# Kernel tuning notes

Hardware: AMD Instinct MI355X
Metric: run time of the kernel (lower is better)

## Reference

```python
"""Hybrid decoder layer with parallel head groups (Hymba-style), DEPTH layers plus a final RMSNorm.

Each layer does the following:
  h = RMSNorm(x)
  [q | k | v | z_attn | u_ssm | z_ssm] = h @ W_in            (one combined input projection)
  attention head group: MoBA block-sparse causal attention with rotary q/k (8 heads x 64)
  SSM channel groups  : S5 complex-diagonal MIMO SSM (32 groups x 16 ch, 64 complex states each) + GLU
  each branch output is multiplied by SiLU(its gate path)
  x = x + concat([attn, ssm]) @ W_out                         (one output projection)
Finally the output is RMSNorm(x).

Inputs:  x (BATCH, SEQ, D_MODEL) float32, plus per-layer parameters stacked on a leading DEPTH axis.
Output:  (BATCH, SEQ, D_MODEL).
"""
import math
import jax
import jax.numpy as jnp
from jax import lax

D_MODEL = 1024
BATCH = 8
SEQ = 2048
DEPTH = 1

HEAD_DIM = 64
ATTN_HEADS = D_MODEL // 128
ATTN_WIDTH = ATTN_HEADS * HEAD_DIM
MOBA_BLOCK = 256
MOBA_TOP_K = 3
QUERY_CHUNK = 32
ROPE_THETA = 10000.0
SSM_GROUP_DIM = 16
SSM_GROUPS = D_MODEL // 32
SSM_WIDTH = SSM_GROUPS * SSM_GROUP_DIM
SSM_STATE = 64
DT_MIN = 1e-3
DT_MAX = 1e-1
MIX_WIDTH = ATTN_WIDTH + SSM_WIDTH
IN_PROJ_WIDTH = 4 * ATTN_WIDTH + 2 * SSM_WIDTH
NORM_EPS = 1e-6
NEG_INF = -1e30


def rms_norm(x, g):
    xf = x.astype(jnp.float32)
    y = xf * lax.rsqrt(jnp.mean(xf * xf, axis=-1, keepdims=True) + NORM_EPS)
    return (y * g.astype(jnp.float32)).astype(x.dtype)


def rotary(t):
    L, dh = t.shape[2], t.shape[3]
    half = dh // 2
    inv_freq = 1.0 / (ROPE_THETA ** (jnp.arange(half, dtype=jnp.float32) / half))
    ang = jnp.arange(L, dtype=jnp.float32)[:, None] * inv_freq[None, :]
    cos, sin = jnp.cos(ang), jnp.sin(ang)
    tf = t.astype(jnp.float32)
    t1, t2 = tf[..., :half], tf[..., half:]
    out = jnp.concatenate([t1 * cos - t2 * sin, t2 * cos + t1 * sin], axis=-1)
    return out.astype(t.dtype)


def moba_attention(q, k, v):
    """Causal MoBA attention. q,k,v: (B, H, L, dh) with rotary applied. Returns (B, H, L, dh).
    Each query keeps its own block (causal inside) plus the top-min(3, #fully-past blocks)
    past blocks ranked by q . mean_k(block); the selected blocks' keys/values are gathered."""
    Bsz, H, L, dh = q.shape
    nb = -(-L // MOBA_BLOCK)
    pad = nb * MOBA_BLOCK - L
    kb = jnp.pad(k, ((0, 0), (0, 0), (0, pad), (0, 0))).reshape(Bsz, H, nb, MOBA_BLOCK, dh)
    vb = jnp.pad(v, ((0, 0), (0, 0), (0, pad), (0, 0))).reshape(Bsz, H, nb, MOBA_BLOCK, dh)
    k_mean = jnp.mean(kb.astype(jnp.float32), axis=3)
    n_sel = min(MOBA_TOP_K, nb - 1)
    scale = 1.0 / math.sqrt(dh)
    n_chunks = L // QUERY_CHUNK
    q_chunks = q.reshape(Bsz, H, n_chunks, QUERY_CHUNK, dh).transpose(2, 0, 1, 3, 4)
    b_idx = jnp.arange(Bsz)[:, None, None, None]
    h_idx = jnp.arange(H)[None, :, None, None]

    def chunk_fn(args):
        ci, qc = args
        start = ci * QUERY_CHUNK
        q_pos = start + jnp.arange(QUERY_CHUNK)
        own = start // MOBA_BLOCK
        k_own = lax.dynamic_index_in_dim(kb, own, axis=2, keepdims=False)
        v_own = lax.dynamic_index_in_dim(vb, own, axis=2, keepdims=False)
        key_pos = own * MOBA_BLOCK + jnp.arange(MOBA_BLOCK)
        s_own = jnp.einsum('bhqd,bhkd->bhqk', qc, k_own).astype(jnp.float32) * scale
        s_own = jnp.where(key_pos[None, :] <= q_pos[:, None], s_own, NEG_INF)
        if n_sel == 0:
            p_own = jax.nn.softmax(s_own, axis=-1).astype(v.dtype)
            return jnp.einsum('bhqk,bhkd->bhqd', p_own, v_own)
        gate = jnp.einsum('bhqd,bhnd->bhqn', qc.astype(jnp.float32), k_mean)
        gate = jnp.where(jnp.arange(nb) < own, gate, NEG_INF)
        _, idx = lax.top_k(gate, n_sel)
        valid = jnp.arange(n_sel) < own
        k_sel = kb[b_idx, h_idx, idx]
        v_sel = vb[b_idx, h_idx, idx]
        s_sel = jnp.einsum('bhqd,bhqnkd->bhqnk', qc, k_sel).astype(jnp.float32) * scale
        s_sel = jnp.where(valid[:, None], s_sel, NEG_INF)
        s_all = jnp.concatenate([s_sel.reshape(Bsz, H, QUERY_CHUNK, n_sel * MOBA_BLOCK), s_own], axis=-1)
        p = jax.nn.softmax(s_all, axis=-1).astype(v.dtype)
        p_sel = p[..., : n_sel * MOBA_BLOCK].reshape(Bsz, H, QUERY_CHUNK, n_sel, MOBA_BLOCK)
        p_own = p[..., n_sel * MOBA_BLOCK:]
        return (jnp.einsum('bhqnk,bhqnkd->bhqd', p_sel, v_sel)
                + jnp.einsum('bhqk,bhkd->bhqd', p_own, v_own))

    out = lax.map(chunk_fn, (jnp.arange(n_chunks), q_chunks))
    return out.transpose(1, 2, 0, 3, 4).reshape(Bsz, H, L, dh)


def s5_branch(u, lam_re, lam_im, b_re, b_im, c_re, c_im, d_skip, log_dt, w_glu, b_glu):
    """S5 MIMO diagonal SSM over channel groups. u: (B, L, SSM_WIDTH) -> (B, L, SSM_WIDTH)."""
    Bsz, L, _ = u.shape
    uf = u.astype(jnp.float32).reshape(Bsz, L, SSM_GROUPS, SSM_GROUP_DIM)
    lam = lax.complex(lam_re.astype(jnp.float32), lam_im.astype(jnp.float32))
    dt = jnp.exp(log_dt.astype(jnp.float32))[:, None]
    lam_bar = jnp.exp(lam * dt)
    b_mat = lax.complex(b_re.astype(jnp.float32), b_im.astype(jnp.float32))
    b_bar = ((lam_bar - 1.0) / lam)[..., None] * b_mat
    bu = jnp.einsum('blgh,gph->blgp', uf.astype(jnp.complex64), b_bar)
    a = jnp.broadcast_to(lam_bar, (L, SSM_GROUPS, SSM_STATE))[None]

    def combine(e1, e2):
        a1, s1 = e1
        a2, s2 = e2
        return a1 * a2, a2 * s1 + s2

    _, xs = lax.associative_scan(combine, (a, bu), axis=1)
    y = (jnp.einsum('blgp,ghp->blgh', jnp.real(xs), c_re.astype(jnp.float32))
         - jnp.einsum('blgp,ghp->blgh', jnp.imag(xs), c_im.astype(jnp.float32))
         + d_skip.astype(jnp.float32) * uf)
    y = jax.nn.gelu(y.reshape(Bsz, L, SSM_WIDTH))
    y = y * jax.nn.sigmoid(y @ w_glu.astype(jnp.float32) + b_glu.astype(jnp.float32))
    return y.astype(u.dtype)


def setup_inputs(seed: int = 0) -> dict:
    key = jax.random.key(seed)
    ks = jax.random.split(key, 16)
    f32 = jnp.float32
    G, P, Hg = SSM_GROUPS, SSM_STATE, SSM_GROUP_DIM
    x = jax.random.normal(ks[0], (BATCH, SEQ, D_MODEL), f32)
    norm_gain = 1.0 + 0.01 * jax.random.normal(ks[1], (DEPTH, D_MODEL), f32)
    w_in = jax.random.normal(ks[2], (DEPTH, D_MODEL, IN_PROJ_WIDTH), f32) * D_MODEL ** -0.5
    w_out = jax.random.normal(ks[3], (DEPTH, MIX_WIDTH, D_MODEL), f32) * MIX_WIDTH ** -0.5
    lam_re = -0.5 + 0.01 * jax.random.normal(ks[4], (DEPTH, G, P), f32)
    lam_im = (jnp.pi * jnp.arange(P, dtype=f32))[None, None, :] + 0.01 * jax.random.normal(ks[5], (DEPTH, G, P), f32)
    b_re = jax.random.normal(ks[6], (DEPTH, G, P, Hg), f32) * (2.0 * Hg) ** -0.5
    b_im = jax.random.normal(ks[7], (DEPTH, G, P, Hg), f32) * (2.0 * Hg) ** -0.5
    c_re = jax.random.normal(ks[8], (DEPTH, G, Hg, P), f32) * (2.0 * P) ** -0.5
    c_im = jax.random.normal(ks[9], (DEPTH, G, Hg, P), f32) * (2.0 * P) ** -0.5
    d_skip = jax.random.normal(ks[10], (DEPTH, G, Hg), f32)
    log_dt = jax.random.uniform(ks[11], (DEPTH, G), f32, minval=math.log(DT_MIN), maxval=math.log(DT_MAX))
    w_glu = jax.random.normal(ks[12], (DEPTH, SSM_WIDTH, SSM_WIDTH), f32) * SSM_WIDTH ** -0.5
    b_glu = 0.01 * jax.random.normal(ks[13], (DEPTH, SSM_WIDTH), f32)
    final_gain = 1.0 + 0.01 * jax.random.normal(ks[14], (D_MODEL,), f32)
    return {"x": x, "norm_gain": norm_gain, "w_in": w_in, "w_out": w_out,
            "lam_re": lam_re, "lam_im": lam_im, "b_re": b_re, "b_im": b_im,
            "c_re": c_re, "c_im": c_im, "d_skip": d_skip, "log_dt": log_dt,
            "w_glu": w_glu, "b_glu": b_glu, "final_gain": final_gain}


def reference(x, norm_gain, w_in, w_out, lam_re, lam_im, b_re, b_im, c_re, c_im,
              d_skip, log_dt, w_glu, b_glu, final_gain):
    Bsz, L, _ = x.shape
    A, S = ATTN_WIDTH, SSM_WIDTH

    def to_heads(t):
        return t.reshape(Bsz, L, ATTN_HEADS, HEAD_DIM).transpose(0, 2, 1, 3)

    for layer in range(DEPTH):
        h = rms_norm(x, norm_gain[layer])
        proj = jnp.einsum('bld,de->ble', h, w_in[layer])
        q, k, v, z_attn, u_ssm, z_ssm = jnp.split(
            proj, [A, 2 * A, 3 * A, 4 * A, 4 * A + S], axis=-1)
        o_attn = moba_attention(rotary(to_heads(q)), rotary(to_heads(k)), to_heads(v))
        o_attn = o_attn.transpose(0, 2, 1, 3).reshape(Bsz, L, A) * jax.nn.silu(z_attn)
        o_ssm = s5_branch(u_ssm, lam_re[layer], lam_im[layer], b_re[layer], b_im[layer],
                          c_re[layer], c_im[layer], d_skip[layer], log_dt[layer],
                          w_glu[layer], b_glu[layer]) * jax.nn.silu(z_ssm)
        mixed = jnp.concatenate([o_attn, o_ssm], axis=-1)
        x = x + jnp.einsum('ble,ed->bld', mixed, w_out[layer])
    return rms_norm(x, final_gain)
```

## Files before the change

### kernel.hip

```cpp
#include <hip/hip_runtime.h>
#include <hip/hip_cooperative_groups.h>
#include <cstdio>
#include <cstdint>
namespace cg = cooperative_groups;

#ifndef ONLY_PH
#define ONLY_PH -1
#endif
#define PH_ON(x) (ONLY_PH < 0 || ONLY_PH == (x))
#ifndef N_LAUNCH
#define N_LAUNCH 1
#endif

#define LAS __attribute__((address_space(3)))
typedef unsigned short bf16_t;
typedef short bf16x8 __attribute__((ext_vector_type(8)));
typedef float f32x4 __attribute__((ext_vector_type(4)));
typedef float f32x16 __attribute__((ext_vector_type(16)));
typedef unsigned u32x2 __attribute__((ext_vector_type(2)));
typedef unsigned u32x4 __attribute__((ext_vector_type(4)));

constexpr int NTOK = 16384, DM = 1024, SEQ = 2048, NPROJ = 3072;
constexpr int NPH = 8;
constexpr size_t MBy = 1u << 20;
// ... 57 lines not shown
struct XcdBarrier { unsigned* bar; unsigned x; volatile LAS unsigned* st; };
__device__ __forceinline__ XcdBarrier xcd_barrier_post(unsigned* bar, volatile LAS unsigned* st) {
    XcdBarrier b; b.bar = bar; b.x = xb_xcc_id(); b.st = st;
    if (threadIdx.x == 0) (void)xb_add(&bar[XB_XCNT(b.x)], 1u);
    return b;
}
__device__ __forceinline__ void xcd_barrier_complete(unsigned* bar, unsigned x, unsigned& nloc, unsigned& nx) {
    const unsigned G = 256u;
    unsigned sum, cnt, mine, sp = 0u;
    for (;;) {
        sum = 0u; cnt = 0u; mine = 0u;
#pragma unroll
        for (unsigned j = 0; j < 16; ++j) { const unsigned c = xb_ld(&bar[XB_XCNT(j)]); sum += c; cnt += (c > 0u) ? 1u : 0u; mine = (j == x) ? c : mine; }
        if (sum == G) break;
        __builtin_amdgcn_s_sleep(1);
        if ((++sp & 255u) == 0u) { if (xb_ld(&bar[XB_TMO])) break; if (sp > XB_SPIN_CAP) { atomicAdd(&bar[XB_TMO], 1u); break; } }
    }
    nloc = mine > 0u ? mine : 1u; nx = cnt > 0u ? cnt : 1u;
}
__device__ __forceinline__ void xcd_barrier(const XcdBarrier& b) {
    asm volatile("s_waitcnt vmcnt(0)" ::: "memory");
    __syncthreads();
    if (threadIdx.x == 0) {
        unsigned* bar = b.bar;
        __builtin_amdgcn_s_waitcnt(0);
        unsigned nloc = b.st[0], nx = b.st[1];
        if (nloc == 0u) { xcd_barrier_complete(bar, b.x, nloc, nx); b.st[0] = nloc; b.st[1] = nx; }
        const unsigned old = xb_add(&bar[XB_XSUB(b.x)], 1u);
        const unsigned gen = old / nloc;
        if (old + 1u == (gen + 1u) * nloc) {
            __builtin_amdgcn_fence(__ATOMIC_RELEASE, "agent");
            asm volatile("s_waitcnt vmcnt(0)" ::: "memory");
            const unsigned og = xb_add(&bar[XB_TOP], 1u);
            const unsigned tg = og / nx;
            if (og + 1u == (tg + 1u) * nx) xb_add(&bar[XB_TOPGEN], 1u);
            else XB_SPIN(xb_ld(&bar[XB_TOPGEN]) == tg, bar);
            __builtin_amdgcn_fence(__ATOMIC_ACQUIRE, "agent");
            xb_add(&bar[XB_XGEN(b.x)], 1u);
            asm volatile("s_waitcnt vmcnt(0)" ::: "memory");
        } else {
            XB_SPIN(xb_ld(&bar[XB_XGEN(b.x)]) == gen, bar);
            __builtin_amdgcn_fence(__ATOMIC_ACQUIRE, "agent");
            asm volatile("s_waitcnt vmcnt(0)" ::: "memory");
        }
    }
    __syncthreads();
}

namespace pg8 {
constexpr int BM = 256, BK = 64, HALF = 128, HTB = HALF * BK * 2, STAGE_BYTES = 8 * HTB, NXCD = 8, WGM = 8;
__device__ __forceinline__ int lds_byte(int r, int c) { const int st = (r >> 4) * 2 + (c >> 5), rr = r & 15, cc = c & 31, ob = rr * 64 + cc * 2; return st * 1024 + (ob ^ (((ob >> 9) & 1) << 5)); }
__device__ __forceinline__ void stage_rc(int b, int& R, int& C) { const int st = b / 1024, sb = b % 1024, swz = sb ^ (((sb >> 9) & 1) << 5); R = (st >> 1) * 16 + swz / 64; C = (st & 1) * 32 + (swz % 64) / 2; }
struct Unit { int pm, pn; };
struct Gemm { const bf16_t* A; const bf16_t* Bt; int lda, ldb, K; };

struct StaticOrder {
    int nM, nN, nwg, G, c;
    __device__ void init(int M, int N, int G_, int c_) { nM = M / BM; nN = N / BM; nwg = nM * nN; G = G_; c = c_; }
    __device__ bool next(int i, Unit& u) const {
        const long L = (long)i * G + c; if (L >= nwg) return false;
        int wgid = (int)L; { const int q = nwg / NXCD, r = nwg % NXCD, xcd = wgid % NXCD, off = wgid / NXCD; wgid = (xcd < r ? xcd * (q + 1) : r * (q + 1) + (xcd - r) * q) + off; }
        const int nig = WGM * nN, gid = wgid / nig, fm = gid * WGM, gsz = (nM - fm) < WGM ? (nM - fm) : WGM;
        u.pm = fm + ((wgid % nig) % gsz); u.pn = (wgid % nig) / gsz; return true;
    }
};
struct GroupOrder {
    int G, c;
    __device__ bool next(int i, Unit& u) const { const int L = i * G + c; if (L >= 128) return false; u.pm = L; u.pn = L >> 2; return true; }
};

struct OneUnit {
    int pm, pn;
    __device__ bool next(int i, Unit& u) const { if (i) return false; u.pm = pm; u.pn = pn; return true; }
};

template <bool AFTER = false, bool ALIGN_EPI = true, bool SP2 = true, class Epi, class Sched>
__device__ __forceinline__ void gemm_phase(LAS unsigned char* lds, const Gemm g, const Sched& S, const Epi& E) {
    const int tid = threadIdx.x, wid = __builtin_amdgcn_readfirstlane(tid >> 6), lane = tid & 63, wr = wid >> 2, wc = wid & 3, fr = lane & 15, fq = lane >> 4;
    const int K = g.K, nt = K / BK;
    unsigned voffA[2], voffB[2];
#pragma unroll
    for (int i = 0; i < 2; ++i) { int R, C; stage_rc(tid * 16 + i * 8192, R, C); voffA[i] = (unsigned)(R * g.lda + C) * 2u; voffB[i] = (unsigned)(R * g.ldb + C) * 2u; }
    const size_t kstep = (size_t)(BK * 2);
    const size_t hstepA = (size_t)HALF * g.lda * 2, hstepB = (size_t)HALF * g.ldb * 2;
    const size_t tstepA = 2 * hstepA, tstepB = 2 * hstepB;
    const unsigned ldsw = (unsigned)wid * 1024u;
    const int aoff = lds_byte(wr * 64 + fr, fq * 8), boff = lds_byte(wc * 32 + fr, fq * 8);
#define PG8_SA(b, h) (((b) * 2 + (h)) * HTB)
#define PG8_SB(b, h) ((4 + (b) * 2 + (h)) * HTB)
#define PG8_STAGE(bufoff, gbase, voff) do { _Pragma("unroll") for (int _i = 0; _i < 2; ++_i) \
        __builtin_amdgcn_global_load_lds((const unsigned*)((const char*)(gbase) + (voff)[_i]), (LAS unsigned*)(lds + (bufoff) + ldsw + _i * 8192), 16, 0, 0); } while (0)
#define PG8_LDA(dst, b, h) do { _Pragma("unroll") for (int m = 0; m < 4; ++m) _Pragma("unroll") for (int k = 0; k < 2; ++k) dst[m][k] = *(const LAS bf16x8*)(lds + PG8_SA(b, h) + aoff + m * 2048 + k * 1024); } while (0)
#define PG8_LDB(dst, b, h) do { _Pragma("unroll") for (int n = 0; n < 2; ++n) _Pragma("unroll") for (int k = 0; k < 2; ++k) dst[n][k] = *(const LAS bf16x8*)(lds + PG8_SB(b, h) + boff + n * 2048 + k * 1024); } while (0)
#define PG8_MMA(ai, bj, At, Bt) do { __builtin_amdgcn_s_setprio(1); _Pragma("unroll") for (int m = 0; m < 4; ++m) _Pragma("unroll") for (int n = 0; n < 2; ++n) _Pragma("unroll") for (int k = 0; k < 2; ++k) \
        acc[ai][bj][m][n] = __builtin_amdgcn_mfma_f32_16x16x32_bf16(Bt[n][k], At[m][k], acc[ai][bj][m][n], 0, 0, 0); __builtin_amdgcn_s_setprio(0); } while (0)
#define PG8_WAIT_V(n) asm volatile("s_waitcnt vmcnt(" #n ")" ::: "memory")
#define PG8_WAIT_L(n) asm volatile("s_waitcnt lgkmcnt(" #n ")" ::: "memory")
#define PG8_BAR __builtin_amdgcn_s_barrier()
#define PG8_SCHED __builtin_amdgcn_sched_barrier(0)
    Unit cur, nxt; int ui = 0;
    if (!S.next(0, cur)) return;
    f32x4 acc[2][2][4][2];
#pragma unroll
    for (int a = 0; a < 2; ++a)
#pragma unroll
        for (int b = 0; b < 2; ++b)
#pragma unroll
            for (int m = 0; m < 4; ++m)
#pragma unroll
                for (int n = 0; n < 2; ++n) acc[a][b][m][n] = (f32x4){0.f, 0.f, 0.f, 0.f};
    bf16x8 At[4][2], B0[2][2], B1[2][2];
    const char* cA = (const char*)g.A + (size_t)cur.pm * tstepA; const char* cB = (const char*)g.Bt + (size_t)cur.pn * tstepB;
    if constexpr (SP2) {
        PG8_STAGE(PG8_SB(0, 0), cB, voffB); PG8_STAGE(PG8_SB(0, 1), cB + hstepB, voffB); PG8_STAGE(PG8_SA(0, 0), cA, voffA); PG8_STAGE(PG8_SA(0, 1), cA + hstepA, voffA);
        if (wr == 1) PG8_BAR;
        PG8_WAIT_V(2); PG8_BAR;
        PG8_STAGE(PG8_SB(1, 0), cB + kstep, voffB); PG8_STAGE(PG8_SA(1, 0), cA + kstep, voffA); PG8_STAGE(PG8_SB(1, 1), cB + hstepB + kstep, voffB);
        PG8_WAIT_V(6); PG8_BAR;
    } else {
        PG8_STAGE(PG8_SB(0, 0), cB, voffB); PG8_STAGE(PG8_SA(0, 0), cA, voffA); PG8_STAGE(PG8_SB(0, 1), cB + hstepB, voffB); PG8_STAGE(PG8_SA(0, 1), cA + hstepA, voffA);
        if (wr == 1) PG8_BAR;
        PG8_WAIT_V(4); PG8_BAR;
        PG8_STAGE(PG8_SB(1, 0), cB + kstep, voffB); PG8_STAGE(PG8_SA(1, 0), cA + kstep, voffA); PG8_STAGE(PG8_SB(1, 1), cB + hstepB + kstep, voffB);
        PG8_WAIT_V(6); PG8_BAR;
    }
    for (;;) {
        const bool has_next = S.next(ui + 1, nxt);
        const char* nA = has_next ? (const char*)g.A + (size_t)nxt.pm * tstepA : cA; const char* nB = has_next ? (const char*)g.Bt + (size_t)nxt.pn * tstepB : cB;
        for (int t = 0; t < nt; t += 2) {
            const bool last = (t == nt - 2);
            const char* a1 = cA + (size_t)(t + 1) * kstep;
            const char* a2 = last ? nA : cA + (size_t)(t + 2) * kstep; const char* b2 = last ? nB : cB + (size_t)(t + 2) * kstep;
            const char* a3 = a2 + kstep; const char* b3 = b2 + kstep;
            if constexpr (SP2) {
            PG8_LDB(B0, 0, 0); PG8_LDB(B1, 0, 1); PG8_SCHED; PG8_LDA(At, 0, 0); PG8_STAGE(PG8_SA(1, 1), a1 + hstepA, voffA);
            PG8_WAIT_V(8); PG8_WAIT_L(0); PG8_BAR; PG8_MMA(0, 0, At, B0); PG8_MMA(0, 1, At, B1); PG8_BAR; PG8_SCHED;
            PG8_LDA(At, 0, 1); PG8_STAGE(PG8_SB(0, 0), b2, voffB); PG8_STAGE(PG8_SB(0, 1), b2 + hstepB, voffB); PG8_STAGE(PG8_SA(0, 0), a2, voffA);
            PG8_WAIT_V(8); PG8_WAIT_L(0); PG8_BAR; PG8_MMA(1, 0, At, B0); PG8_MMA(1, 1, At, B1); PG8_BAR; PG8_SCHED;
// ... 400 lines not shown
    }
    if (sub == 0 && tid < 64) { float* L16 = (float*)(p.ws + WS_LAM16) + (g * 64 + tid) * 2; L16[0] = lkr[16 * 64 + tid]; L16[1] = lki[16 * 64 + tid]; }
    __syncthreads();
}

__device__ __forceinline__ void phase_prep(const Params& p, LAS unsigned char* lds) {
    const int tid = threadIdx.x, lane = tid & 63, wave = tid >> 6, G = 256, bid = blockIdx.x;
    for (int item = bid; item < 256; item += G) ssm_group_prep(p, item, (LAS float*)lds);
    const int gw = bid * 8 + wave, NGW = G * 8;
    {
        bf16_t* XB = (bf16_t*)(p.ws + WS_XB); float* RS = (float*)(p.ws + WS_RS);
        for (int row = gw; row < NTOK; row += NGW) {
            const f32x4* xr = (const f32x4*)(p.x + (size_t)row * DM) + lane;
            f32x4 v[4]; float s = 0.f;
#pragma unroll
            for (int j = 0; j < 4; ++j) { v[j] = xr[64 * j]; s += (v[j][0] * v[j][0] + v[j][1] * v[j][1]) + (v[j][2] * v[j][2] + v[j][3] * v[j][3]); }
            s = wave_sum(s);
            if (lane == 0) RS[row] = 1.0f / sqrtf(s * (1.f / DM) + 1e-6f);
            u32x2* o = (u32x2*)(XB + (size_t)row * DM) + lane;
#pragma unroll
            for (int j = 0; j < 4; ++j) o[64 * j] = (u32x2){pk2(v[j][0], v[j][1]), pk2(v[j][2], v[j][3])};
        }
    }
    {
        LAS float* scr = (LAS float*)(lds + 49152) + wave * (64 * 33);
        constexpr int I_IN = (DM / 64) * (NPROJ / 32), I_OUT = (DM / 64) * (DM / 32), I_GLU = (512 / 64) * (512 / 32);
        for (int it = gw; it < I_IN + I_OUT + I_GLU; it += NGW) {
            int r = it;
            if (r < I_IN) { transpose_item<0>(p.w_in, DM, NPROJ, (bf16_t*)(p.ws + WS_WINT), p.norm_gain, scr, r, lane); continue; } r -= I_IN;
            if (r < I_OUT) { transpose_item<1>(p.w_out, DM, DM, (bf16_t*)(p.ws + WS_WOUTT), nullptr, scr, r, lane); continue; } r -= I_OUT;
            transpose_item<1>(p.w_glu, 512, 512, (bf16_t*)(p.ws + WS_WGLUT), nullptr, scr, r, lane);
        }
    }
    {
        float* COS = (float*)(p.ws + WS_COS); float* SIN = (float*)(p.ws + WS_SIN); float* KSUM = (float*)(p.ws + WS_KSUM);
        for (int i = bid * 512 + tid; i < SEQ * 32; i += G * 512) {
            const int pos = i >> 5, f = i & 31;
            const float inv = 1.0f / powf(10000.0f, (float)f * (1.f / 32.f));
            const float ang = (float)pos * inv; float sn, cs; sincosf(ang, &sn, &cs);
            COS[i] = cs; SIN[i] = sn;
        }
        for (int i = bid * 512 + tid; i < 4096; i += G * 512) KSUM[i] = 0.f;
    }
}

__device__ __forceinline__ int swap23(int r) { return (r & ~12) | ((r & 4) << 1) | ((r & 8) >> 1); }

typedef float f32x2 __attribute__((ext_vector_type(2)));
__device__ __forceinline__ float max3f(float a, float b, float c) { float r; asm("v_max3_f32 %0, %1, %2, %3" : "=v"(r) : "v"(a), "v"(b), "v"(c)); return r; }
template <bool DIAG>
__device__ __forceinline__ void attn_tile(LAS unsigned char* B, unsigned kf_off, unsigned vf_off, const bf16x8 (&qf)[4], f32x16& O0, f32x16& O1, float& mrun, float& lrun,
                                          bool on, int kpos0, int qpos, int hh) {
    constexpr int ROWB = 144;
    f32x16 st0, st1;
#pragma unroll
    for (int i = 0; i < 16; ++i) { st0[i] = 0.f; st1[i] = 0.f; }
#pragma unroll
    for (int s = 0; s < 4; ++s) {
        const bf16x8 k0 = *(const LAS bf16x8*)(B + kf_off + s * 32), k1 = *(const LAS bf16x8*)(B + kf_off + 32 * ROWB + s * 32);
        st0 = __builtin_amdgcn_mfma_f32_32x32x16_bf16(k0, qf[s], st0, 0, 0, 0);
        st1 = __builtin_amdgcn_mfma_f32_32x32x16_bf16(k1, qf[s], st1, 0, 0, 0);
    }
    if (DIAG) {
#pragma unroll
        for (int i = 0; i < 16; ++i) {
            const int key = kpos0 + (i & 7) + 8 * hh + 16 * (i >> 3);
            if (key > qpos) st0[i] = -1e30f;
            if (key + 32 > qpos) st1[i] = -1e30f;
        }
    }
    float mx = max3f(st0[0], st0[1], st0[2]);
#pragma unroll
    for (int i = 3; i < 15; i += 2) mx = max3f(mx, st0[i], st0[i + 1]);
    mx = max3f(mx, st0[15], st1[0]);
#pragma unroll
    for (int i = 1; i < 15; i += 2) mx = max3f(mx, st1[i], st1[i + 1]);
    mx = fmaxf(mx, st1[15]);
    mx = fmaxf(mx, __shfl_xor(mx, 32));
    const bool grow = on && (mx > mrun + 8.f);
    if (__ballot(grow) != 0ull) {
        const float mnew = grow ? mx : mrun;
        const float alpha = __builtin_amdgcn_exp2f(mrun - mnew);
        lrun *= alpha; mrun = mnew;
#pragma unroll
        for (int i = 0; i < 16; ++i) { O0[i] *= alpha; O1[i] *= alpha; }
    }
    const float msub = on ? mrun : 1e30f;
    f32x2 rs2 = (f32x2){0.f, 0.f};
    const f32x2 ms2 = (f32x2){msub, msub};
#pragma unroll
    for (int i = 0; i < 16; i += 2) {
        f32x2 a = (f32x2){st0[i], st0[i + 1]} - ms2, c = (f32x2){st1[i], st1[i + 1]} - ms2;
        a[0] = __builtin_amdgcn_exp2f(a[0]); a[1] = __builtin_amdgcn_exp2f(a[1]); c[0] = __builtin_amdgcn_exp2f(c[0]); c[1] = __builtin_amdgcn_exp2f(c[1]);
        st0[i] = a[0]; st0[i + 1] = a[1]; st1[i] = c[0]; st1[i + 1] = c[1];
        rs2 += a + c;
    }
    float rsum = rs2[0] + rs2[1];
    rsum += __shfl_xor(rsum, 32);
    lrun += rsum;
#pragma unroll
    for (int s4 = 0; s4 < 4; ++s4) {
        u32x4 t4;
        if (s4 < 2) t4 = (u32x4){pk2(st0[8 * s4], st0[8 * s4 + 1]), pk2(st0[8 * s4 + 2], st0[8 * s4 + 3]), pk2(st0[8 * s4 + 4], st0[8 * s4 + 5]), pk2(st0[8 * s4 + 6], st0[8 * s4 + 7])};
        else { const int s = s4 - 2; t4 = (u32x4){pk2(st1[8 * s], st1[8 * s + 1]), pk2(st1[8 * s + 2], st1[8 * s + 3]), pk2(st1[8 * s + 4], st1[8 * s + 5]), pk2(st1[8 * s + 6], st1[8 * s + 7])}; }
        const bf16x8 pf = __builtin_bit_cast(bf16x8, t4);
        const bf16x8 v0 = *(const LAS bf16x8*)(B + vf_off + s4 * 32), v1 = *(const LAS bf16x8*)(B + vf_off + 32 * ROWB + s4 * 32);
        O0 = __builtin_amdgcn_mfma_f32_32x32x16_bf16(v0, pf, O0, 0, 0, 0);
        O1 = __builtin_amdgcn_mfma_f32_32x32x16_bf16(v1, pf, O1, 0, 0, 0);
    }
}

__device__ __forceinline__ void phase_attn(const Params& p, LAS unsigned char* lds, unsigned* queue) {
    const int tid = threadIdx.x, lane = tid & 63, w = __builtin_amdgcn_readfirstlane(tid >> 6), r = lane & 31, hh = lane >> 5;
    const bf16_t* Qg = (const bf16_t*)(p.ws + WS_Q); const bf16_t* Kg = (const bf16_t*)(p.ws + WS_K); const bf16_t* VTg = (const bf16_t*)(p.ws + WS_VT);
    const bf16_t* SZA = (const bf16_t*)(p.ws + WS_SZA); const float* KSUM = (const float*)(p.ws + WS_KSUM);
    bf16_t* MIXED = (bf16_t*)(p.ws + WS_XB);
    constexpr int ROWB = 144, TILEB = 64 * ROWB, BUFB = 2 * TILEB;
    const int srow = tid >> 3, sch = tid & 7;
    const unsigned st_off = (unsigned)(srow * ROWB + sch * 16);
    const unsigned kf_off = (unsigned)(swap23(r) * ROWB + hh * 16);
    const unsigned vf_off = (unsigned)(TILEB + r * ROWB + hh * 16);
    volatile LAS unsigned* tick = (volatile LAS unsigned*)(lds + 131072 + 8);
    for (;;) {
        if (tid == 0) *tick = __hip_atomic_fetch_add(queue, 1u, __ATOMIC_RELAXED, __HIP_MEMORY_SCOPE_AGENT);
        __syncthreads();
        const int idx = (int)*tick;
        if (idx >= 512) break;
        const int blk = 7 - (idx >> 6), bh = idx & 63, b = bh >> 3, h = bh & 7;
        const int qpos = blk * 256 + w * 32 + r;
        const bf16_t* Qp = Qg + ((size_t)bh * 2048 + qpos) * 64 + 8 * hh;
        bf16x8 qf[4];
#pragma unroll
        for (int s = 0; s < 4; ++s) qf[s] = *(const bf16x8*)(Qp + 16 * s);
        unsigned selmask;
        if (blk <= 3) selmask = (1u << blk) - 1u;
        else {
            float v1 = -3e38f, v2 = -3e38f, v3 = -3e38f; int i1 = 0, i2 = 0, i3 = 0;
#pragma unroll
            for (int j = 0; j < 7; ++j) {
                if (j < blk) {
                    const float* ks = KSUM + ((size_t)bh * 8 + j) * 64 + 8 * hh;
                    float gsum = 0.f;
#pragma unroll
                    for (int s = 0; s < 4; ++s) {
                        const f32x4 k0 = *(const f32x4*)(ks + 16 * s), k1 = *(const f32x4*)(ks + 16 * s + 4);
                        gsum += bf2f((unsigned short)qf[s][0]) * k0[0] + bf2f((unsigned short)qf[s][1]) * k0[1] + bf2f((unsigned short)qf[s][2]) * k0[2] + bf2f((unsigned short)qf[s][3]) * k0[3]
                              + bf2f((unsigned short)qf[s][4]) * k1[0] + bf2f((unsigned short)qf[s][5]) * k1[1] + bf2f((unsigned short)qf[s][6]) * k1[2] + bf2f((unsigned short)qf[s][7]) * k1[3];
                    }
                    gsum += __shfl_xor(gsum, 32);
                    if (gsum > v1) { v3 = v2; i3 = i2; v2 = v1; i2 = i1; v1 = gsum; i1 = j; }
                    else if (gsum > v2) { v3 = v2; i3 = i2; v2 = gsum; i2 = j; }
                    else if (gsum > v3) { v3 = gsum; i3 = j; }
                }
            }
            selmask = (1u << i1) | (1u << i2) | (1u << i3);
        }
        f32x16 O0, O1;
#pragma unroll
        for (int i = 0; i < 16; ++i) { O0[i] = 0.f; O1[i] = 0.f; }
        float mrun = -1e30f, lrun = 0.f;
        const int ntile = 4 + 4 * blk;
        const bf16_t* Kst = Kg + ((size_t)bh * 2048 + srow) * 64 + sch * 8;
        const bf16_t* Vst = VTg + ((size_t)bh * 64 + srow) * 2048 + sch * 8;
        u32x4 kreg[2], vreg[2];
#pragma unroll
        for (int q = 0; q < 2; ++q) { const int kp = blk * 256 + 64 * q; kreg[q] = *(const u32x4*)(Kst + (size_t)kp * 64); vreg[q] = *(const u32x4*)(Vst + kp); }
#pragma unroll
        for (int q = 0; q < 2; ++q) { *(LAS u32x4*)(lds + q * BUFB + st_off) = kreg[q]; *(LAS u32x4*)(lds + q * BUFB + TILEB + st_off) = vreg[q]; }
        __syncthreads();
        for (int n = 0; n < ntile; n += 2) {
            if (n + 2 < ntile) {
#pragma unroll
                for (int q = 0; q < 2; ++q) { const int m = n + 2 + q; const int kp = m < 4 ? blk * 256 + 64 * m : ((m - 4) >> 2) * 256 + 64 * ((m - 4) & 3);
                    kreg[q] = *(const u32x4*)(Kst + (size_t)kp * 64); vreg[q] = *(const u32x4*)(Vst + kp); }
            }
            LAS unsigned char* SB = lds + ((n >> 1) & 1) * (2 * BUFB);
#pragma unroll
            for (int q = 0; q < 2; ++q) {
                const int nn = n + q;
                const int kpos0 = nn < 4 ? blk * 256 + 64 * nn : ((nn - 4) >> 2) * 256 + 64 * ((nn - 4) & 3);
                LAS unsigned char* B = SB + q * BUFB;
                if (nn < 4) {
                    const int dt_ = w >> 1;
                    if (nn == dt_) attn_tile<true>(B, kf_off, vf_off, qf, O0, O1, mrun, lrun, true, kpos0, qpos, hh);
                    else if (nn < dt_) attn_tile<false>(B, kf_off, vf_off, qf, O0, O1, mrun, lrun, true, kpos0, qpos, hh);
                } else {
                    const bool on = (selmask >> ((nn - 4) >> 2)) & 1u;
                    if (__ballot(on) != 0ull) attn_tile<false>(B, kf_off, vf_off, qf, O0, O1, mrun, lrun, on, kpos0, qpos, hh);
                }
            }
            if (n + 2 < ntile) { LAS unsigned char* Bn = lds + (((n >> 1) + 1) & 1) * (2 * BUFB);
#pragma unroll
                for (int q = 0; q < 2; ++q) { *(LAS u32x4*)(Bn + q * BUFB + st_off) = kreg[q]; *(LAS u32x4*)(Bn + q * BUFB + TILEB + st_off) = vreg[q]; } }
            __syncthreads();
        }
        const float inv = 1.f / lrun;
        const size_t row = (size_t)b * 2048 + qpos;
#pragma unroll
        for (int dt = 0; dt < 2; ++dt)
#pragma unroll
            for (int g4 = 0; g4 < 4; ++g4) {
                const int d0 = 32 * dt + 8 * g4 + 4 * hh;
                const u32x2 z2 = *(const u32x2*)(SZA + row * 512 + h * 64 + d0);
                float o0, o1, o2, o3;
                if (dt == 0) { o0 = O0[4 * g4]; o1 = O0[4 * g4 + 1]; o2 = O0[4 * g4 + 2]; o3 = O0[4 * g4 + 3]; }
                else { o0 = O1[4 * g4]; o1 = O1[4 * g4 + 1]; o2 = O1[4 * g4 + 2]; o3 = O1[4 * g4 + 3]; }
                o0 *= inv * bflo(z2[0]); o1 *= inv * bfhi(z2[0]); o2 *= inv * bflo(z2[1]); o3 *= inv * bfhi(z2[1]);
                *(u32x2*)(MIXED + row * 1024 + h * 64 + d0) = (u32x2){pk2(o0, o1), pk2(o2, o3)};
            }
    }
}

__device__ __forceinline__ void scan_unit(const Params& p, LAS unsigned char* lds, int L) {
    const int tid = threadIdx.x, lane = tid & 63, wave = __builtin_amdgcn_readfirstlane(tid >> 6);
    float* SST = (float*)(p.ws + WS_SST); bf16_t* XU = (bf16_t*)(p.ws + WS_XU); const float* L16 = (const float*)(p.ws + WS_LAM16);
    LAS float* E = (LAS float*)lds;
    const int g = L >> 2;
    const float lr = L16[(g * 64 + lane) * 2], li = L16[(g * 64 + lane) * 2 + 1];
    float pr = lr, pi = li;
#pragma unroll
    for (int q = 0; q < 4; ++q) { const float nr = pr * pr - pi * pi, ni = 2.f * pr * pi; pr = nr; pi = ni; }
    for (int bb = 0; bb < 2; ++bb) {
        const size_t base = (size_t)256 * L + 128 * bb + 16 * wave;
        float sr[16], si[16];
#pragma unroll
        for (int c = 0; c < 16; ++c) { sr[c] = __hip_atomic_load(SST + (base + c) * 128 + lane, __ATOMIC_RELAXED, __HIP_MEMORY_SCOPE_AGENT); si[c] = __hip_atomic_load(SST + (base + c) * 128 + 64 + lane, __ATOMIC_RELAXED, __HIP_MEMORY_SCOPE_AGENT); }
        float er = 0.f, ei = 0.f;
#pragma unroll
        for (int c = 0; c < 16; ++c) { const float nr = lr * er - li * ei + sr[c], ni = lr * ei + li * er + si[c]; er = nr; ei = ni; }
        E[(wave * 2) * 64 + lane] = er; E[(wave * 2 + 1) * 64 + lane] = ei;
        __syncthreads();
        float Xr = 0.f, Xi = 0.f;
        for (int s2 = 0; s2 < wave; ++s2) { const float e_r = E[(s2 * 2) * 64 + lane], e_i = E[(s2 * 2 + 1) * 64 + lane]; const float nr = pr * Xr - pi * Xi + e_r, ni = pr * Xi + pi * Xr + e_i; Xr = nr; Xi = ni; }
#pragma unroll
        for (int c = 0; c < 16; ++c) {
            const size_t R = base + c;
            XU[R * 384 + lane] = (bf16_t)(pk2(Xr, 0.f) & 0xffffu); XU[R * 384 + 64 + lane] = (bf16_t)(pk2(Xi, 0.f) & 0xffffu);
            const float nr = lr * Xr - li * Xi + sr[c], ni = lr * Xi + li * Xr + si[c]; Xr = nr; Xi = ni;
        }
        __syncthreads();
    }
}

__device__ __forceinline__ void phase_norm(const Params& p) {
    const int tid = threadIdx.x, lane = tid & 63, wave = tid >> 6, G = gridDim.x;
    const float* SSQ = (const float*)(p.ws + WS_SSQ);
    f32x4 gn[4];
#pragma unroll
    for (int j = 0; j < 4; ++j) gn[j] = *((const f32x4*)p.final_gain + lane + 64 * j);
    for (int row = blockIdx.x * 8 + wave; row < NTOK; row += 8 * G) {
        float s = 0.f;
#pragma unroll
        for (int i = 0; i < 16; ++i) s += SSQ[row * 16 + i];
        const float rinv = 1.0f / sqrtf(s * (1.f / DM) + 1e-6f);
        f32x4* o = (f32x4*)(p.out + (size_t)row * DM) + lane;
#pragma unroll
        for (int j = 0; j < 4; ++j) { f32x4 v = o[64 * j]; v = v * rinv * gn[j]; o[64 * j] = v; }
    }
}

__global__ __launch_bounds__(512, 2) void hymba_fwd(Params p) {
    extern __shared__ __attribute__((aligned(16))) unsigned char shm_raw[];
    LAS unsigned char* lds = (LAS unsigned char*)shm_raw;
    cg::grid_group grid = cg::this_grid();
    constexpr int G = 256;
    const int bid = blockIdx.x;
    unsigned char* ws = p.ws;
#if N_LAUNCH == 1
    constexpr int lo = 0, hi = NPH;
#else
    const int lo = p.ph_lo, hi = p.ph_hi;
#endif
    if (threadIdx.x < 4) ((LAS unsigned*)(lds + 131072))[threadIdx.x] = 0u;
    __syncthreads();
    XcdBarrier xbar = xcd_barrier_post((unsigned*)(ws + WS_BAR), (volatile LAS unsigned*)(lds + 131072));
    if (hi > 1000) grid.sync();
#define IN(k) (PH_ON(k) && lo <= (k) && (k) < hi)
#define SEAM(k) do { if (lo <= (k) && (k) + 1 < hi) xcd_barrier(xbar); } while (0)
    if (IN(0)) { phase_prep(p, lds); }
    SEAM(0);
    if (IN(1)) {
        pg8::Gemm g{(const bf16_t*)(ws + WS_XB), (const bf16_t*)(ws + WS_WINT), DM, DM, DM};
        pg8::StaticOrder S; S.init(NTOK, NPROJ, G, bid);
        EpiInProj E{(const float*)(ws + WS_RS), (const float*)(ws + WS_COS), (const float*)(ws + WS_SIN),
                    (bf16_t*)(ws + WS_Q), (bf16_t*)(ws + WS_K), (bf16_t*)(ws + WS_VT), (bf16_t*)(ws + WS_SZA), (bf16_t*)(ws + WS_SZS), (bf16_t*)(ws + WS_XU), (float*)(ws + WS_KSUM)};
        pg8::gemm_phase(lds, g, S, E);
    }
    SEAM(1);
    if (IN(2)) {
        unsigned* cnt = (unsigned*)(ws + WS_BAR) + XCD_BAR_WORDS;
        if (bid < 128) {
            const int L = bid;
            {
                pg8::Gemm g{(const bf16_t*)(ws + WS_XU) + 128, (const bf16_t*)(ws + WS_WST), 384, 256, 256};
                pg8::OneUnit S{L, L >> 2};
                EpiS E{(float*)(ws + WS_SST)};
                pg8::gemm_phase<false, true, false>(lds, g, S, E);
            }
            asm volatile("s_waitcnt vmcnt(0)" ::: "memory");
            __syncthreads();
            scan_unit(p, lds, L);
            asm volatile("s_waitcnt vmcnt(0)" ::: "memory");
            __syncthreads();
            {
                pg8::Gemm g{(const bf16_t*)(ws + WS_XU), (const bf16_t*)(ws + WS_WCAT), 384, 384, 384};
                pg8::OneUnit S{L, L >> 2};
                EpiY E{(bf16_t*)(ws + WS_YG)};
                pg8::gemm_phase<false, true, false>(lds, g, S, E);
            }
            asm volatile("s_waitcnt vmcnt(0)" ::: "memory");
            __syncthreads();
            if (threadIdx.x == 0) {
                __builtin_amdgcn_fence(__ATOMIC_RELEASE, "agent");
                asm volatile("s_waitcnt vmcnt(0)" ::: "memory");
                __hip_atomic_fetch_add(cnt + 64 * (L & 3), 1u, __ATOMIC_RELAXED, __HIP_MEMORY_SCOPE_AGENT);
            }
        }
        if (bid < 128) {
            const int U = bid;
            const int pm = U >> 1, pn = U & 1;
            if (threadIdx.x == 0) {
                unsigned sp = 0;
                while (__hip_atomic_load(cnt + 64 * (pm >> 4), __ATOMIC_RELAXED, __HIP_MEMORY_SCOPE_AGENT) < 32u) { __builtin_amdgcn_s_sleep(2); if (++sp > (1u << 22)) break; }
                __builtin_amdgcn_fence(__ATOMIC_ACQUIRE, "agent");
                asm volatile("s_waitcnt vmcnt(0)" ::: "memory");
            }
            __syncthreads();
            pg8::Gemm g{(const bf16_t*)(ws + WS_YG), (const bf16_t*)(ws + WS_WGLUT), 512, 512, 512};
            pg8::OneUnit S{pm, pn};
            EpiGlu E{(const bf16_t*)(ws + WS_YG), (const bf16_t*)(ws + WS_SZS), p.b_glu, (bf16_t*)(ws + WS_XB)};
            pg8::gemm_phase<false, true, false>(lds, g, S, E);
        }
        phase_attn(p, lds, cnt + 256);
    }
    SEAM(2);
    if (G == 256) {
        if (IN(6)) {
            pg8::Gemm g{(const bf16_t*)(ws + WS_XB), (const bf16_t*)(ws + WS_WOUTT), DM, DM, DM};
            pg8::StaticOrder S; S.init(NTOK, DM, G, bid);
            EpiOutFused E{p.x, p.out, (float*)(ws + WS_SSQ), p.final_gain, xbar};
            pg8::gemm_phase<true, false, true>(lds, g, S, E);
        }
    } else {
        if (IN(6)) {
            pg8::Gemm g{(const bf16_t*)(ws + WS_XB), (const bf16_t*)(ws + WS_WOUTT), DM, DM, DM};
            pg8::StaticOrder S; S.init(NTOK, DM, G, bid);
            EpiOut E{p.x, p.out, (float*)(ws + WS_SSQ)};
            pg8::gemm_phase(lds, g, S, E);
        }
        SEAM(6);
        if (IN(7)) { phase_norm(p); }
    }
#undef IN
#undef SEAM
}

extern "C" void kernel_launch(void* const* d_in, const int* in_sizes, int n_in, void* d_out, int out_size, void* d_ws, size_t ws_size, hipStream_t stream) {
    static int grid = 0;
    if (grid == 0) {
        if (n_in != 15 || in_sizes[0] != NTOK * DM || out_size != NTOK * DM || ws_size < WS_END) { fprintf(stderr, "kernel_launch: unexpected shapes (n_in %d, in0 %d, out %d, ws %zu)\n", n_in, n_in > 0 ? in_sizes[0] : -1, out_size, ws_size); grid = -1; return; }
        int dev = 0, cus = 0, per_cu = 0;
        (void)hipGetDevice(&dev); (void)hipDeviceGetAttribute(&cus, hipDeviceAttributeMultiprocessorCount, dev);
        if (hipFuncSetAttribute((const void*)hymba_fwd, hipFuncAttributeMaxDynamicSharedMemorySize, LDS_BYTES) != hipSuccess) { fprintf(stderr, "kernel_launch: hipFuncSetAttribute failed\n"); grid = -1; return; }
        if (hipOccupancyMaxActiveBlocksPerMultiprocessor(&per_cu, (const void*)hymba_fwd, 512, LDS_BYTES) != hipSuccess || per_cu < 1) { fprintf(stderr, "kernel_launch: occupancy query says %d\n", per_cu); per_cu = 1; }
        (void)hipGetLastError();
        if (cus != 256) { fprintf(stderr, "kernel_launch: built for a 256-CU device (one workgroup per CU), found %d CUs; nothing launched\n", cus); grid = -1; return; }
        grid = 256;
    }
    if (grid < 0) return;
    if (hipMemsetAsync((char*)d_ws + WS_BAR, 0, (XCD_BAR_WORDS + 512) * 4, stream) != hipSuccess) { fprintf(stderr, "kernel_launch: memset of barrier words failed\n"); return; }
    Params p{};
    p.x = (const float*)d_in[0]; p.norm_gain = (const float*)d_in[1]; p.w_in = (const float*)d_in[2]; p.w_out = (const float*)d_in[3];
    p.lam_re = (const float*)d_in[4]; p.lam_im = (const float*)d_in[5]; p.b_re = (const float*)d_in[6]; p.b_im = (const float*)d_in[7];
    p.c_re = (const float*)d_in[8]; p.c_im = (const float*)d_in[9]; p.d_skip = (const float*)d_in[10]; p.log_dt = (const float*)d_in[11];
    p.w_glu = (const float*)d_in[12]; p.b_glu = (const float*)d_in[13]; p.final_gain = (const float*)d_in[14];
    p.out = (float*)d_out; p.ws = (unsigned char*)d_ws;
#if N_LAUNCH == 1
    p.ph_lo = 0; p.ph_hi = NPH;
    void* args[] = {&p};
    hipError_t e = hipLaunchCooperativeKernel((const void*)hymba_fwd, dim3(grid), dim3(512), args, LDS_BYTES, stream);
    if (e != hipSuccess) fprintf(stderr, "cooperative launch failed: %s (grid %d)\n", hipGetErrorString(e), grid);
#else
    for (int ph = 0; ph < NPH; ++ph) {
        p.ph_lo = ph; p.ph_hi = ph + 1;
        hipLaunchKernelGGL(hymba_fwd, dim3(grid), dim3(512), LDS_BYTES, stream, p);
    }
#endif
}
```

Baseline: 335.0 us.

## Fold max subtraction into MFMA init, pair past-block attention tiles, constexpr GEMM dims

The attention tile now seeds the score accumulators with -mrun, so the running-max subtraction is absorbed into the QK MFMA. Online-softmax rescaling is then driven by a relative threshold on those shifted scores. A new attn_tile2 handles the two 64-key tiles of a selected past block together, doing one max reduction, one rescale check and one shuffle per pair instead of per tile. Separately, GEMM leading dimensions, K and the static tile-order grid size become compile-time template parameters, which removes runtime index arithmetic. In exchange, mrun now starts at 0 instead of -inf, and StaticOrder hardcodes G=256 even on the non-256 path.

```diff
diff --git a/kernel.hip b/kernel.hip
--- a/kernel.hip
+++ b/kernel.hip
@@ -133,15 +133,16 @@
 __device__ __forceinline__ int lds_byte(int r, int c) { const int st = (r >> 4) * 2 + (c >> 5), rr = r & 15, cc = c & 31, ob = rr * 64 + cc * 2; return st * 1024 + (ob ^ (((ob >> 9) & 1) << 5)); }
 __device__ __forceinline__ void stage_rc(int b, int& R, int& C) { const int st = b / 1024, sb = b % 1024, swz = sb ^ (((sb >> 9) & 1) << 5); R = (st >> 1) * 16 + swz / 64; C = (st & 1) * 32 + (swz % 64) / 2; }
 struct Unit { int pm, pn; };
-struct Gemm { const bf16_t* A; const bf16_t* Bt; int lda, ldb, K; };
-
+struct Gemm { const bf16_t* A; const bf16_t* Bt; };
+
+template <int M, int N>
 struct StaticOrder {
-    int nM, nN, nwg, G, c;
-    __device__ void init(int M, int N, int G_, int c_) { nM = M / BM; nN = N / BM; nwg = nM * nN; G = G_; c = c_; }
+    static constexpr int nM = M / BM, nN = N / BM, nwg = nM * nN, G = 256;
+    int c;
     __device__ bool next(int i, Unit& u) const {
-        const long L = (long)i * G + c; if (L >= nwg) return false;
-        int wgid = (int)L; { const int q = nwg / NXCD, r = nwg % NXCD, xcd = wgid % NXCD, off = wgid / NXCD; wgid = (xcd < r ? xcd * (q + 1) : r * (q + 1) + (xcd - r) * q) + off; }
-        const int nig = WGM * nN, gid = wgid / nig, fm = gid * WGM, gsz = (nM - fm) < WGM ? (nM - fm) : WGM;
+        const int L = i * G + c; if (L >= nwg) return false;
+        int wgid = L; { constexpr int q = nwg / NXCD, r = nwg % NXCD; const int xcd = wgid % NXCD, off = wgid / NXCD; wgid = (xcd < r ? xcd * (q + 1) : r * (q + 1) + (xcd - r) * q) + off; }
+        constexpr int nig = WGM * nN; const int gid = wgid / nig, fm = gid * WGM, gsz = (nM - fm) < WGM ? (nM - fm) : WGM;
         u.pm = fm + ((wgid % nig) % gsz); u.pn = (wgid % nig) / gsz; return true;
     }
 };
@@ -155,16 +156,16 @@
     __device__ bool next(int i, Unit& u) const { if (i) return false; u.pm = pm; u.pn = pn; return true; }
 };
 
-template <bool AFTER = false, bool ALIGN_EPI = true, bool SP2 = true, class Epi, class Sched>
+template <int LDA, int LDB, int KK, bool AFTER = false, bool ALIGN_EPI = true, bool SP2 = true, class Epi, class Sched>
 __device__ __forceinline__ void gemm_phase(LAS unsigned char* lds, const Gemm g, const Sched& S, const Epi& E) {
     const int tid = threadIdx.x, wid = __builtin_amdgcn_readfirstlane(tid >> 6), lane = tid & 63, wr = wid >> 2, wc = wid & 3, fr = lane & 15, fq = lane >> 4;
-    const int K = g.K, nt = K / BK;
+    constexpr int K = KK, nt = K / BK;
     unsigned voffA[2], voffB[2];
 #pragma unroll
-    for (int i = 0; i < 2; ++i) { int R, C; stage_rc(tid * 16 + i * 8192, R, C); voffA[i] = (unsigned)(R * g.lda + C) * 2u; voffB[i] = (unsigned)(R * g.ldb + C) * 2u; }
-    const size_t kstep = (size_t)(BK * 2);
-    const size_t hstepA = (size_t)HALF * g.lda * 2, hstepB = (size_t)HALF * g.ldb * 2;
-    const size_t tstepA = 2 * hstepA, tstepB = 2 * hstepB;
+    for (int i = 0; i < 2; ++i) { int R, C; stage_rc(tid * 16 + i * 8192, R, C); voffA[i] = (unsigned)(R * LDA + C) * 2u; voffB[i] = (unsigned)(R * LDB + C) * 2u; }
+    constexpr size_t kstep = (size_t)(BK * 2);
+    constexpr size_t hstepA = (size_t)HALF * LDA * 2, hstepB = (size_t)HALF * LDB * 2;
+    constexpr size_t tstepA = 2 * hstepA, tstepB = 2 * hstepB;
     const unsigned ldsw = (unsigned)wid * 1024u;
     const int aoff = lds_byte(wr * 64 + fr, fq * 8), boff = lds_byte(wc * 32 + fr, fq * 8);
 #define PG8_SA(b, h) (((b) * 2 + (h)) * HTB)
@@ -671,9 +672,10 @@
 __device__ __forceinline__ void attn_tile(LAS unsigned char* B, unsigned kf_off, unsigned vf_off, const bf16x8 (&qf)[4], f32x16& O0, f32x16& O1, float& mrun, float& lrun,
                                           bool on, int kpos0, int qpos, int hh) {
     constexpr int ROWB = 144;
+    const float cinit = on ? -mrun : -1e30f;
     f32x16 st0, st1;
 #pragma unroll
-    for (int i = 0; i < 16; ++i) { st0[i] = 0.f; st1[i] = 0.f; }
+    for (int i = 0; i < 16; ++i) { st0[i] = cinit; st1[i] = cinit; }
 #pragma unroll
     for (int s = 0; s < 4; ++s) {
         const bf16x8 k0 = *(const LAS bf16x8*)(B + kf_off + s * 32), k1 = *(const LAS bf16x8*)(B + kf_off + 32 * ROWB + s * 32);
@@ -696,25 +698,17 @@
     for (int i = 1; i < 15; i += 2) mx = max3f(mx, st1[i], st1[i + 1]);
     mx = fmaxf(mx, st1[15]);
     mx = fmaxf(mx, __shfl_xor(mx, 32));
-    const bool grow = on && (mx > mrun + 8.f);
+    const bool grow = on && (mx > 8.f);
     if (__ballot(grow) != 0ull) {
-        const float mnew = grow ? mx : mrun;
-        const float alpha = __builtin_amdgcn_exp2f(mrun - mnew);
-        lrun *= alpha; mrun = mnew;
-#pragma unroll
-        for (int i = 0; i < 16; ++i) { O0[i] *= alpha; O1[i] *= alpha; }
-    }
-    const float msub = on ? mrun : 1e30f;
-    f32x2 rs2 = (f32x2){0.f, 0.f};
-    const f32x2 ms2 = (f32x2){msub, msub};
-#pragma unroll
-    for (int i = 0; i < 16; i += 2) {
-        f32x2 a = (f32x2){st0[i], st0[i + 1]} - ms2, c = (f32x2){st1[i], st1[i + 1]} - ms2;
-        a[0] = __builtin_amdgcn_exp2f(a[0]); a[1] = __builtin_amdgcn_exp2f(a[1]); c[0] = __builtin_amdgcn_exp2f(c[0]); c[1] = __builtin_amdgcn_exp2f(c[1]);
-        st0[i] = a[0]; st0[i + 1] = a[1]; st1[i] = c[0]; st1[i + 1] = c[1];
-        rs2 += a + c;
-    }
-    float rsum = rs2[0] + rs2[1];
+        const float d = grow ? mx : 0.f;
+        const float alpha = __builtin_amdgcn_exp2f(-d);
+        lrun *= alpha; mrun += d;
+#pragma unroll
+        for (int i = 0; i < 16; ++i) { O0[i] *= alpha; O1[i] *= alpha; st0[i] -= d; st1[i] -= d; }
+    }
+    float rsum = 0.f;
+#pragma unroll
+    for (int i = 0; i < 16; ++i) { const float p0 = __builtin_amdgcn_exp2f(st0[i]), p1 = __builtin_amdgcn_exp2f(st1[i]); st0[i] = p0; st1[i] = p1; rsum += p0; rsum += p1; }
     rsum += __shfl_xor(rsum, 32);
     lrun += rsum;
 #pragma unroll
@@ -727,6 +721,57 @@
         O0 = __builtin_amdgcn_mfma_f32_32x32x16_bf16(v0, pf, O0, 0, 0, 0);
         O1 = __builtin_amdgcn_mfma_f32_32x32x16_bf16(v1, pf, O1, 0, 0, 0);
     }
+}
+
+__device__ __forceinline__ void attn_tile2(LAS unsigned char* BA, LAS unsigned char* BB, unsigned kf_off, unsigned vf_off, const bf16x8 (&qf)[4], f32x16& O0, f32x16& O1, float& mrun, float& lrun, bool on) {
+    constexpr int ROWB = 144;
+    const float cinit = on ? -mrun : -1e30f;
+    f32x16 sa0, sa1, sb0, sb1;
+#pragma unroll
+    for (int i = 0; i < 16; ++i) { sa0[i] = cinit; sa1[i] = cinit; sb0[i] = cinit; sb1[i] = cinit; }
+#pragma unroll
+    for (int s = 0; s < 4; ++s) {
+        const bf16x8 k0 = *(const LAS bf16x8*)(BA + kf_off + s * 32), k1 = *(const LAS bf16x8*)(BA + kf_off + 32 * ROWB + s * 32);
+        const bf16x8 k2 = *(const LAS bf16x8*)(BB + kf_off + s * 32), k3 = *(const LAS bf16x8*)(BB + kf_off + 32 * ROWB + s * 32);
+        sa0 = __builtin_amdgcn_mfma_f32_32x32x16_bf16(k0, qf[s], sa0, 0, 0, 0);
+        sa1 = __builtin_amdgcn_mfma_f32_32x32x16_bf16(k1, qf[s], sa1, 0, 0, 0);
+        sb0 = __builtin_amdgcn_mfma_f32_32x32x16_bf16(k2, qf[s], sb0, 0, 0, 0);
+        sb1 = __builtin_amdgcn_mfma_f32_32x32x16_bf16(k3, qf[s], sb1, 0, 0, 0);
+    }
+    float mx = max3f(sa0[0], sa0[1], sa0[2]), my = max3f(sb0[0], sb0[1], sb0[2]);
+#pragma unroll
+    for (int i = 3; i < 15; i += 2) { mx = max3f(mx, sa0[i], sa0[i + 1]); my = max3f(my, sb0[i], sb0[i + 1]); }
+    mx = max3f(mx, sa0[15], sa1[0]); my = max3f(my, sb0[15], sb1[0]);
+#pragma unroll
+    for (int i = 1; i < 15; i += 2) { mx = max3f(mx, sa1[i], sa1[i + 1]); my = max3f(my, sb1[i], sb1[i + 1]); }
+    mx = max3f(mx, sa1[15], fmaxf(my, sb1[15]));
+    mx = fmaxf(mx, __shfl_xor(mx, 32));
+    const bool grow = on && (mx > 8.f);
+    if (__ballot(grow) != 0ull) {
+        const float d = grow ? mx : 0.f;
+        const float alpha = __builtin_amdgcn_exp2f(-d);
+        lrun *= alpha; mrun += d;
+#pragma unroll
+        for (int i = 0; i < 16; ++i) { O0[i] *= alpha; O1[i] *= alpha; sa0[i] -= d; sa1[i] -= d; sb0[i] -= d; sb1[i] -= d; }
+    }
+    float rsum = 0.f;
+#define AT2_EXP(S0, S1) _Pragma("unroll") for (int i = 0; i < 16; ++i) { const float p0 = __builtin_amdgcn_exp2f(S0[i]), p1 = __builtin_amdgcn_exp2f(S1[i]); S0[i] = p0; S1[i] = p1; rsum += p0; rsum += p1; }
+#define AT2_PV(S0, S1, BUF) _Pragma("unroll") for (int s4 = 0; s4 < 4; ++s4) { \
+        u32x4 t4; \
+        if (s4 < 2) t4 = (u32x4){pk2(S0[8 * s4], S0[8 * s4 + 1]), pk2(S0[8 * s4 + 2], S0[8 * s4 + 3]), pk2(S0[8 * s4 + 4], S0[8 * s4 + 5]), pk2(S0[8 * s4 + 6], S0[8 * s4 + 7])}; \
+        else { const int s_ = s4 - 2; t4 = (u32x4){pk2(S1[8 * s_], S1[8 * s_ + 1]), pk2(S1[8 * s_ + 2], S1[8 * s_ + 3]), pk2(S1[8 * s_ + 4], S1[8 * s_ + 5]), pk2(S1[8 * s_ + 6], S1[8 * s_ + 7])}; } \
+        const bf16x8 pf = __builtin_bit_cast(bf16x8, t4); \
+        const bf16x8 v0 = *(const LAS bf16x8*)(BUF + vf_off + s4 * 32), v1 = *(const LAS bf16x8*)(BUF + vf_off + 32 * ROWB + s4 * 32); \
+        O0 = __builtin_amdgcn_mfma_f32_32x32x16_bf16(v0, pf, O0, 0, 0, 0); \
+        O1 = __builtin_amdgcn_mfma_f32_32x32x16_bf16(v1, pf, O1, 0, 0, 0); }
+    AT2_EXP(sa0, sa1)
+    AT2_PV(sa0, sa1, BA)
+    AT2_EXP(sb0, sb1)
+    AT2_PV(sb0, sb1, BB)
+#undef AT2_EXP
+#undef AT2_PV
+    rsum += __shfl_xor(rsum, 32);
+    lrun += rsum;
 }
 
 __device__ __forceinline__ void phase_attn(const Params& p, LAS unsigned char* lds, unsigned* queue) {
@@ -777,7 +822,7 @@
         f32x16 O0, O1;
 #pragma unroll
         for (int i = 0; i < 16; ++i) { O0[i] = 0.f; O1[i] = 0.f; }
-        float mrun = -1e30f, lrun = 0.f;
+        float mrun = 0.f, lrun = 0.f;
         const int ntile = 4 + 4 * blk;
         const bf16_t* Kst = Kg + ((size_t)bh * 2048 + srow) * 64 + sch * 8;
         const bf16_t* Vst = VTg + ((size_t)bh * 64 + srow) * 2048 + sch * 8;
@@ -794,18 +839,18 @@
                     kreg[q] = *(const u32x4*)(Kst + (size_t)kp * 64); vreg[q] = *(const u32x4*)(Vst + kp); }
             }
             LAS unsigned char* SB = lds + ((n >> 1) & 1) * (2 * BUFB);
-#pragma unroll
-            for (int q = 0; q < 2; ++q) {
-                const int nn = n + q;
-                const int kpos0 = nn < 4 ? blk * 256 + 64 * nn : ((nn - 4) >> 2) * 256 + 64 * ((nn - 4) & 3);
-                LAS unsigned char* B = SB + q * BUFB;
-                if (nn < 4) {
+            if (n >= 4) {
+                const bool on = (selmask >> ((n - 4) >> 2)) & 1u;
+                if (__ballot(on) != 0ull) attn_tile2(SB, SB + BUFB, kf_off, vf_off, qf, O0, O1, mrun, lrun, on);
+            } else {
+#pragma unroll
+                for (int q = 0; q < 2; ++q) {
+                    const int nn = n + q;
+                    const int kpos0 = blk * 256 + 64 * nn;
+                    LAS unsigned char* B = SB + q * BUFB;
                     const int dt_ = w >> 1;
                     if (nn == dt_) attn_tile<true>(B, kf_off, vf_off, qf, O0, O1, mrun, lrun, true, kpos0, qpos, hh);
                     else if (nn < dt_) attn_tile<false>(B, kf_off, vf_off, qf, O0, O1, mrun, lrun, true, kpos0, qpos, hh);
-                } else {
-                    const bool on = (selmask >> ((nn - 4) >> 2)) & 1u;
-                    if (__ballot(on) != 0ull) attn_tile<false>(B, kf_off, vf_off, qf, O0, O1, mrun, lrun, on, kpos0, qpos, hh);
                 }
             }
             if (n + 2 < ntile) { LAS unsigned char* Bn = lds + (((n >> 1) + 1) & 1) * (2 * BUFB);
@@ -899,11 +944,11 @@
     if (IN(0)) { phase_prep(p, lds); }
     SEAM(0);
     if (IN(1)) {
-        pg8::Gemm g{(const bf16_t*)(ws + WS_XB), (const bf16_t*)(ws + WS_WINT), DM, DM, DM};
-        pg8::StaticOrder S; S.init(NTOK, NPROJ, G, bid);
+        pg8::Gemm g{(const bf16_t*)(ws + WS_XB), (const bf16_t*)(ws + WS_WINT)};
+        pg8::StaticOrder<NTOK, NPROJ> S{bid};
         EpiInProj E{(const float*)(ws + WS_RS), (const float*)(ws + WS_COS), (const float*)(ws + WS_SIN),
                     (bf16_t*)(ws + WS_Q), (bf16_t*)(ws + WS_K), (bf16_t*)(ws + WS_VT), (bf16_t*)(ws + WS_SZA), (bf16_t*)(ws + WS_SZS), (bf16_t*)(ws + WS_XU), (float*)(ws + WS_KSUM)};
-        pg8::gemm_phase(lds, g, S, E);
+        pg8::gemm_phase<DM, DM, DM>(lds, g, S, E);
     }
     SEAM(1);
     if (IN(2)) {
@@ -911,10 +956,10 @@
         if (bid < 128) {
             const int L = bid;
             {
-                pg8::Gemm g{(const bf16_t*)(ws + WS_XU) + 128, (const bf16_t*)(ws + WS_WST), 384, 256, 256};
+                pg8::Gemm g{(const bf16_t*)(ws + WS_XU) + 128, (const bf16_t*)(ws + WS_WST)};
                 pg8::OneUnit S{L, L >> 2};
                 EpiS E{(float*)(ws + WS_SST)};
-                pg8::gemm_phase<false, true, false>(lds, g, S, E);
+                pg8::gemm_phase<384, 256, 256, false, true, false>(lds, g, S, E);
             }
             asm volatile("s_waitcnt vmcnt(0)" ::: "memory");
             __syncthreads();
@@ -922,10 +967,10 @@
             asm volatile("s_waitcnt vmcnt(0)" ::: "memory");
             __syncthreads();
             {
-                pg8::Gemm g{(const bf16_t*)(ws + WS_XU), (const bf16_t*)(ws + WS_WCAT), 384, 384, 384};
+                pg8::Gemm g{(const bf16_t*)(ws + WS_XU), (const bf16_t*)(ws + WS_WCAT)};
                 pg8::OneUnit S{L, L >> 2};
                 EpiY E{(bf16_t*)(ws + WS_YG)};
-                pg8::gemm_phase<false, true, false>(lds, g, S, E);
+                pg8::gemm_phase<384, 384, 384, false, true, false>(lds, g, S, E);
             }
             asm volatile("s_waitcnt vmcnt(0)" ::: "memory");
             __syncthreads();
@@ -945,27 +990,27 @@
                 asm volatile("s_waitcnt vmcnt(0)" ::: "memory");
             }
             __syncthreads();
-            pg8::Gemm g{(const bf16_t*)(ws + WS_YG), (const bf16_t*)(ws + WS_WGLUT), 512, 512, 512};
+            pg8::Gemm g{(const bf16_t*)(ws + WS_YG), (const bf16_t*)(ws + WS_WGLUT)};
             pg8::OneUnit S{pm, pn};
             EpiGlu E{(const bf16_t*)(ws + WS_YG), (const bf16_t*)(ws + WS_SZS), p.b_glu, (bf16_t*)(ws + WS_XB)};
-            pg8::gemm_phase<false, true, false>(lds, g, S, E);
+            pg8::gemm_phase<512, 512, 512, false, true, false>(lds, g, S, E);
         }
         phase_attn(p, lds, cnt + 256);
     }
     SEAM(2);
     if (G == 256) {
         if (IN(6)) {
-            pg8::Gemm g{(const bf16_t*)(ws + WS_XB), (const bf16_t*)(ws + WS_WOUTT), DM, DM, DM};
-            pg8::StaticOrder S; S.init(NTOK, DM, G, bid);
+            pg8::Gemm g{(const bf16_t*)(ws + WS_XB), (const bf16_t*)(ws + WS_WOUTT)};
+            pg8::StaticOrder<NTOK, DM> S{bid};
             EpiOutFused E{p.x, p.out, (float*)(ws + WS_SSQ), p.final_gain, xbar};
-            pg8::gemm_phase<true, false, true>(lds, g, S, E);
+            pg8::gemm_phase<DM, DM, DM, true, false, true>(lds, g, S, E);
         }
     } else {
         if (IN(6)) {
-            pg8::Gemm g{(const bf16_t*)(ws + WS_XB), (const bf16_t*)(ws + WS_WOUTT), DM, DM, DM};
-            pg8::StaticOrder S; S.init(NTOK, DM, G, bid);
+            pg8::Gemm g{(const bf16_t*)(ws + WS_XB), (const bf16_t*)(ws + WS_WOUTT)};
+            pg8::StaticOrder<NTOK, DM> S{bid};
             EpiOut E{p.x, p.out, (float*)(ws + WS_SSQ)};
-            pg8::gemm_phase(lds, g, S, E);
+            pg8::gemm_phase<DM, DM, DM>(lds, g, S, E);
         }
         SEAM(6);
         if (IN(7)) { phase_norm(p); }
```

Measured after the change: 331.0 us. Within noise of the previous version (-1.2%).
